# Kernel tuning notes

Hardware: AMD Instinct MI355X
Metric: run time of the kernel (lower is better)

The kernel has to match this reference:

```python
"""One layer of a hybrid autoregressive decoder trunk with parallel gated token mixers.

Layer (pre-norm, plain residual adds):
  n   = RMSNorm(h)
  one combined projection n @ w_in -> [q_A | k_A | v_A | q_B | k_B | v_B | gate_A | gate_B]
  A: LongNet-style dilated sliding-window attention (8 heads, partial rotary on the
     first quarter of head dims, theta=500000); each head attends under the three
     (window, dilation) patterns (128,1), (512,4), (2048,16) over keys gathered by
     stride, outputs combined by their softmax denominators.
  B: stick-breaking attention (8 heads, no positional encoding, strictly causal),
     swept in 128-query blocks.
  y = (sigmoid(gate_A) * (o_A @ w_up_a) + sigmoid(gate_B) * (o_B @ w_up_b)) @ w_out
  h = h + y
  h = h + MemoryCrossAttention(RMSNorm(h), RMSNorm(mem))   (4 heads, 256 memory tokens)
  h = h + SwiGLU(RMSNorm(h))
Final RMSNorm.

Inputs:  x (BATCH, SEQ, D_MODEL) f32, mem (BATCH, 256, D_MODEL) f32,
         positions (BATCH, SEQ) int32, per-layer weights stacked on a leading DEPTH axis.
Output:  (BATCH, SEQ, D_MODEL).
"""
import jax, jax.numpy as jnp
from jax import lax
import numpy as np

D_MODEL = 1024
BATCH = 16
SEQ = 2048
DEPTH = 1

HEAD_DIM = 64
N_HEADS_DIL = 8
N_HEADS_SB = 8
DIL_WIDTH = N_HEADS_DIL * HEAD_DIM
SB_WIDTH = N_HEADS_SB * HEAD_DIM
DIL_PATTERNS = ((128, 1), (512, 4), (2048, 16))
BLOCK = 128
ROPE_THETA = 500000.0
ROPE_DIM = HEAD_DIM // 4
N_MEM = 256
N_HEADS_MEM = 4
MEM_HEAD_DIM = 128
MEM_WIDTH = N_HEADS_MEM * MEM_HEAD_DIM
D_FF = -(-(8 * D_MODEL) // (3 * 256)) * 256
IN_COLS = 3 * DIL_WIDTH + 3 * SB_WIDTH + 2 * D_MODEL
RMS_EPS = 1e-6
MAX_POS_OFFSET = 1024


def _rmsnorm(x, g):
    xf = x.astype(jnp.float32)
    y = xf * lax.rsqrt(jnp.mean(xf * xf, axis=-1, keepdims=True) + RMS_EPS)
    return (y * g.astype(jnp.float32)).astype(x.dtype)


def _partial_rope(x, positions):
    half = ROPE_DIM // 2
    inv_freq = ROPE_THETA ** (-jnp.arange(half, dtype=jnp.float32) / half)
    ang = positions.astype(jnp.float32)[:, None, :, None] * inv_freq
    cos, sin = jnp.cos(ang), jnp.sin(ang)
    xf = x.astype(jnp.float32)
    x1, x2 = xf[..., :half], xf[..., half:ROPE_DIM]
    out = jnp.concatenate([x1 * cos - x2 * sin, x2 * cos + x1 * sin, xf[..., ROPE_DIM:]], axis=-1)
    return out.astype(x.dtype)


def _dilated_pattern(q, k, v, window, dilation):
    """Causal dilated sliding window: query t reads t - j*dilation, j = 0..window/dilation.
    Keys are gathered by stride: positions t = m*dilation + r form residue streams r,
    inside which this is a banded window of window/dilation previous keys plus self.
    Returns normalised output (B,H,S,hd) f32 and log softmax denominator (B,H,S) f32."""
    B, H, S, hd = q.shape
    L = S // dilation
    n_back = window // dilation
    C = BLOCK
    nb = -(-L // C)
    Lp = nb * C

    def to_stream(t):
        t = t.reshape(B, H, L, dilation, hd).transpose(0, 1, 3, 2, 4)
        t = jnp.pad(t, ((0, 0), (0, 0), (0, 0), (0, Lp - L), (0, 0)))
        return t.reshape(B, H, dilation, nb, C, hd)

    def with_prev(t):
        prev = jnp.pad(t, ((0, 0), (0, 0), (0, 0), (1, 0), (0, 0), (0, 0)))[:, :, :, :-1]
        return jnp.concatenate([prev, t], axis=4)

    qs = to_stream(q)
    kb = with_prev(to_stream(k))
    vb = with_prev(to_stream(v)).astype(jnp.float32)
    s = jnp.einsum('bhrnqd,bhrnkd->bhrnqk', qs, kb,
                   preferred_element_type=jnp.float32) * (hd ** -0.5)
    i = jnp.arange(C)[:, None]
    j = jnp.arange(2 * C)[None, :]
    dist = C + i - j
    band = (dist >= 0) & (dist <= n_back)
    in_cur = j >= C
    blk = jnp.arange(nb)[:, None, None]
    valid = band[None] & ((blk > 0) | in_cur[None])
    s = jnp.where(valid, s, -jnp.inf)
    m = jnp.max(s, axis=-1, keepdims=True)
    p = jnp.exp(s - m)
    den = jnp.sum(p, axis=-1)
    o = jnp.einsum('bhrnqk,bhrnkd->bhrnqd', p, vb) / den[..., None]
    lse = m[..., 0] + jnp.log(den)

    def from_stream(t):
        rest = t.shape[5:]
        t = t.reshape((B, H, dilation, Lp) + rest)[:, :, :, :L]
        t = jnp.moveaxis(t, 2, 3)
        return t.reshape((B, H, S) + rest)

    return from_stream(o), from_stream(lse)


def _dilated_attention(q, k, v):
    outs, lses = [], []
    for window, dilation in DIL_PATTERNS:
        o, lse = _dilated_pattern(q, k, v, window, dilation)
        outs.append(o)
        lses.append(lse)
    alpha = jax.nn.softmax(jnp.stack(lses, axis=0), axis=0)
    return jnp.einsum('gbhs,gbhsd->bhsd', alpha, jnp.stack(outs, axis=0))


def _stick_breaking(q, k, v):
    """A[t,s] = sigmoid(z_ts) * prod_{s<j<t} (1 - sigmoid(z_tj)), s < t; o_t = sum_s A[t,s] v_s."""
    B, H, S, hd = q.shape
    nb = S // BLOCK
    qb = q.reshape(B, H, nb, BLOCK, hd).transpose(2, 0, 1, 3, 4)
    vf = v.astype(jnp.float32)
    kpos = jnp.arange(S)

    def block(args):
        qi, bi = args
        z = jnp.einsum('bhqd,bhkd->bhqk', qi, k,
                       preferred_element_type=jnp.float32) * (hd ** -0.5)
        qpos = bi * BLOCK + jnp.arange(BLOCK)
        strict = kpos[None, :] < qpos[:, None]
        log1m = jnp.where(strict, jax.nn.log_sigmoid(-z), 0.0)
        between = lax.cumsum(log1m, axis=3, reverse=True) - log1m
        a = jnp.where(strict, jnp.exp(jax.nn.log_sigmoid(z) + between), 0.0)
        return jnp.einsum('bhqk,bhkd->bhqd', a, vf)

    o = lax.map(block, (qb, jnp.arange(nb)))
    return o.transpose(1, 2, 0, 3, 4).reshape(B, H, S, hd)


def _memory_attention(hn, mem_n, w_q, w_kv, w_o):
    B, S, _ = hn.shape
    q = (hn @ w_q).reshape(B, S, N_HEADS_MEM, MEM_HEAD_DIM)
    kv = mem_n @ w_kv
    k = kv[..., :MEM_WIDTH].reshape(B, N_MEM, N_HEADS_MEM, MEM_HEAD_DIM)
    v = kv[..., MEM_WIDTH:].reshape(B, N_MEM, N_HEADS_MEM, MEM_HEAD_DIM)
    s = jnp.einsum('bshd,bmhd->bhsm', q, k,
                   preferred_element_type=jnp.float32) * (MEM_HEAD_DIM ** -0.5)
    p = jax.nn.softmax(s, axis=-1)
    o = jnp.einsum('bhsm,bmhd->bshd', p, v.astype(jnp.float32))
    return o.reshape(B, S, MEM_WIDTH).astype(hn.dtype) @ w_o


def _swiglu(n, w_gate, w_up, w_down):
    return (jax.nn.silu(n @ w_gate) * (n @ w_up)) @ w_down


def setup_inputs(seed: int = 0) -> dict:
    key = jax.random.key(seed)
    ks = jax.random.split(key, 20)

    def w(k, shape):
        return jax.random.normal(k, shape, jnp.float32) * (shape[-2] ** -0.5)

    def gain(k, shape):
        return 1.0 + 0.01 * jax.random.normal(k, shape, jnp.float32)

    x = jax.random.normal(ks[0], (BATCH, SEQ, D_MODEL), jnp.float32)
    mem = jax.random.normal(ks[1], (BATCH, N_MEM, D_MODEL), jnp.float32)
    offs = jax.random.randint(ks[2], (BATCH, 1), 0, MAX_POS_OFFSET, dtype=jnp.int32)
    positions = offs + jnp.arange(SEQ, dtype=jnp.int32)[None, :]
    return {
        "x": x,
        "mem": mem,
        "positions": positions,
        "g_mix": gain(ks[3], (DEPTH, D_MODEL)),
        "w_in": w(ks[4], (DEPTH, D_MODEL, IN_COLS)),
        "w_up_a": w(ks[5], (DEPTH, DIL_WIDTH, D_MODEL)),
        "w_up_b": w(ks[6], (DEPTH, SB_WIDTH, D_MODEL)),
        "w_out": w(ks[7], (DEPTH, D_MODEL, D_MODEL)),
        "g_mem_q": gain(ks[8], (DEPTH, D_MODEL)),
        "g_mem_kv": gain(ks[9], (DEPTH, D_MODEL)),
        "w_q_mem": w(ks[10], (DEPTH, D_MODEL, MEM_WIDTH)),
        "w_kv_mem": w(ks[11], (DEPTH, D_MODEL, 2 * MEM_WIDTH)),
        "w_o_mem": w(ks[12], (DEPTH, MEM_WIDTH, D_MODEL)),
        "g_ffn": gain(ks[13], (DEPTH, D_MODEL)),
        "w_ffn_gate": w(ks[14], (DEPTH, D_MODEL, D_FF)),
        "w_ffn_up": w(ks[15], (DEPTH, D_MODEL, D_FF)),
        "w_ffn_down": w(ks[16], (DEPTH, D_FF, D_MODEL)),
        "g_final": gain(ks[17], (D_MODEL,)),
    }


def reference(x, mem, positions, g_mix, w_in, w_up_a, w_up_b, w_out, g_mem_q, g_mem_kv,
              w_q_mem, w_kv_mem, w_o_mem, g_ffn, w_ffn_gate, w_ffn_up, w_ffn_down, g_final):
    B, S, _ = x.shape
    split_at = list(np.cumsum([DIL_WIDTH, DIL_WIDTH, DIL_WIDTH,
                               SB_WIDTH, SB_WIDTH, SB_WIDTH, D_MODEL]))

    def heads(t, nh):
        return t.reshape(B, S, nh, HEAD_DIM).transpose(0, 2, 1, 3)

    def merge(t):
        return t.transpose(0, 2, 1, 3).reshape(B, S, -1).astype(x.dtype)

    h = x
    for l in range(DEPTH):
        n = _rmsnorm(h, g_mix[l])
        proj = n @ w_in[l]
        qa, ka, va, qb, kb, vb, gate_a, gate_b = jnp.split(proj, split_at, axis=-1)
        qa = _partial_rope(heads(qa, N_HEADS_DIL), positions)
        ka = _partial_rope(heads(ka, N_HEADS_DIL), positions)
        o_a = merge(_dilated_attention(qa, ka, heads(va, N_HEADS_DIL)))
        o_b = merge(_stick_breaking(heads(qb, N_HEADS_SB), heads(kb, N_HEADS_SB),
                                    heads(vb, N_HEADS_SB)))
        mixed = (jax.nn.sigmoid(gate_a) * (o_a @ w_up_a[l])
                 + jax.nn.sigmoid(gate_b) * (o_b @ w_up_b[l]))
        h = h + mixed @ w_out[l]
        h = h + _memory_attention(_rmsnorm(h, g_mem_q[l]), _rmsnorm(mem, g_mem_kv[l]),
                                  w_q_mem[l], w_kv_mem[l], w_o_mem[l])
        h = h + _swiglu(_rmsnorm(h, g_ffn[l]), w_ffn_gate[l], w_ffn_up[l], w_ffn_down[l])
    return _rmsnorm(h, g_final)
```

## Files before the change

### kernel.hip

```cpp
#include <hip/hip_runtime.h>
#include <hip/hip_cooperative_groups.h>
#include <cstdio>
namespace cg = cooperative_groups;

#define LAS __attribute__((address_space(3)))
typedef unsigned short bf16_t;
typedef short bf16x8 __attribute__((ext_vector_type(8)));
typedef float f32x4 __attribute__((ext_vector_type(4)));
typedef unsigned u32x4 __attribute__((ext_vector_type(4)));
typedef unsigned u32x2 __attribute__((ext_vector_type(2)));

constexpr int BATCH = 16, SEQ = 2048, DM = 1024, T = BATCH * SEQ;
constexpr int HD = 64, NHA = 8, NHB = 8;
constexpr int INC = 5120;
constexpr int C_QA = 0, C_KA = 512, C_VA = 1024, C_QB = 1536, C_KB = 2048, C_VB = 2560, C_GA = 3072, C_GB = 4096;
constexpr int NMEM = 256, MEMW = 512, DFF = 2816;
constexpr float EPS = 1e-6f;

constexpr size_t MiB = 1ull << 20;
constexpr size_t WS_WIN = 0, WS_WUPA = 10 * MiB, WS_WUPB = 11 * MiB, WS_WOUT = 12 * MiB, WS_WQM = 14 * MiB, WS_WKVM = 15 * MiB,
                 WS_WOM = 17 * MiB, WS_WGU = 18 * MiB, WS_WDN = 29 * MiB, WS_MEMN = 36 * MiB, WS_KVM = 44 * MiB,
                 WS_SS1 = 52 * MiB, WS_SS2 = 54 * MiB, WS_SS3 = 56 * MiB, WS_ROPE = 58 * MiB, WS_BAR = 60 * MiB;
constexpr size_t WS_R1 = 64 * MiB;
constexpr size_t WS_PROJ = 128 * MiB;
// ... 220 lines not shown
                const int row = row0 + ai * 128 + m * 16;
                const float rs = ss ? rstd_of(ss, row) : 1.f;
#pragma unroll
                for (int bj = 0; bj < 2; ++bj) {
                    f32x4 v0 = acc[ai][bj][m][0] * rs, v1 = acc[ai][bj][m][1] * rs;
                    if (sig) {
#pragma unroll
                        for (int j = 0; j < 4; ++j) { v0[j] = sigmoidf_(v0[j]); v1[j] = sigmoidf_(v1[j]); }
                    }
                    if (u.pn < rope_below && (wc & 1) == 0) {
                        f32x4 p0, p1;
#pragma unroll
                        for (int j = 0; j < 4; ++j) { p0[j] = __shfl_xor(v0[j], 16); p1[j] = __shfl_xor(v1[j], 16); }
                        if (fq < 2) {
                            const f32x4 c0 = *(const f32x4*)(rope + (size_t)row * 16), c1 = *(const f32x4*)(rope + (size_t)row * 16 + 4);
                            f32x4 s0 = *(const f32x4*)(rope + (size_t)row * 16 + 8), s1 = *(const f32x4*)(rope + (size_t)row * 16 + 12);
                            if (fq == 0) { s0 = -s0; s1 = -s1; }
                            v0 = v0 * c0 + p0 * s0; v1 = v1 * c1 + p1 * s1;
                        }
                    }
                    u32x4 o; o[0] = pk_bf16(v0[0], v0[1]); o[1] = pk_bf16(v0[2], v0[3]); o[2] = pk_bf16(v1[0], v1[1]); o[3] = pk_bf16(v1[2], v1[3]);
                    if (qkv_tiles > 0) {
                        const int col = col0 + bj * 128;
                        if (u.pn < qkv_tiles) *(u32x4*)(O + (size_t)(col >> 9) * ((size_t)T * 512) + ((size_t)((row >> 11) * 8 + ((col >> 6) & 7)) * SEQ + (row & (SEQ - 1))) * 64 + (col & 63)) = o;
                        else *(u32x4*)(gates + (size_t)row * 2048 + (col - 256 * qkv_tiles)) = o;
                    } else *(u32x4*)(O + (size_t)row * ldc + col0 + bj * 128) = o;
                }
            }
    }
};
struct EpiGate {
    static constexpr bool PERM = true, HAS_MID = true;
    const bf16_t* gates; bf16_t* O;
    __device__ __forceinline__ void mid(f32x4 (&acc)[2][2][4][2], const Unit& u, int wr, int wc, int fr, int fq) const {
        int row0 = u.pm * 256 + wr * 64 + fr, col0 = u.pn * 256 + wc * 32 + 8 * fq;
        asm volatile("" : "+v"(row0), "+v"(col0));
#pragma unroll
        for (int ai = 0; ai < 2; ++ai)
#pragma unroll
            for (int m = 0; m < 4; ++m) {
                const int row = row0 + ai * 128 + m * 16;
#pragma unroll
                for (int bj = 0; bj < 2; ++bj) {
                    const int col = col0 + bj * 128;
                    const u32x4 ga = *(const u32x4*)(gates + (size_t)row * 2048 + col), gb = *(const u32x4*)(gates + (size_t)row * 2048 + 1024 + col);
#pragma unroll
                    for (int q = 0; q < 4; ++q) {
                        const float a0 = bflo(ga[q]), a1 = bfhi(ga[q]), b0 = fmaxf(bflo(gb[q]), -60.f), b1 = fmaxf(bfhi(gb[q]), -60.f);
                        const float r0 = (1.f + __expf(-b0)) * __builtin_amdgcn_rcpf(1.f + __expf(-a0)), r1 = (1.f + __expf(-b1)) * __builtin_amdgcn_rcpf(1.f + __expf(-a1));
                        acc[ai][bj][m][q >> 1][(q & 1) * 2] *= r0; acc[ai][bj][m][q >> 1][(q & 1) * 2 + 1] *= r1;
                    }
                }
                __builtin_amdgcn_sched_barrier(0);
            }
    }
    __device__ __forceinline__ void operator()(const f32x4 (&acc)[2][2][4][2], const Unit& u, int wr, int wc, int fr, int fq) const {
        const int row0 = u.pm * 256 + wr * 64 + fr, col0 = u.pn * 256 + wc * 32 + 8 * fq;
#pragma unroll
        for (int ai = 0; ai < 2; ++ai)
#pragma unroll
            for (int m = 0; m < 4; ++m) {
                const int row = row0 + ai * 128 + m * 16;
#pragma unroll
                for (int bj = 0; bj < 2; ++bj) {
                    const int col = col0 + bj * 128;
                    const u32x4 gb = *(const u32x4*)(gates + (size_t)row * 2048 + 1024 + col);
                    float r[8];
#pragma unroll
                    for (int q = 0; q < 4; ++q) {
                        const float b0 = fmaxf(bflo(gb[q]), -60.f), b1 = fmaxf(bfhi(gb[q]), -60.f);
                        r[2 * q] = acc[ai][bj][m][q >> 1][(q & 1) * 2] * __builtin_amdgcn_rcpf(1.f + __expf(-b0));
                        r[2 * q + 1] = acc[ai][bj][m][q >> 1][(q & 1) * 2 + 1] * __builtin_amdgcn_rcpf(1.f + __expf(-b1));
                    }
                    u32x4 o; o[0] = pk_bf16(r[0], r[1]); o[1] = pk_bf16(r[2], r[3]); o[2] = pk_bf16(r[4], r[5]); o[3] = pk_bf16(r[6], r[7]);
                    *(u32x4*)(O + (size_t)row * DM + col) = o;
                }
            }
    }
};
struct EpiRes {
    static constexpr bool PERM = false, HAS_MID = false;
    const float* R; const bf16_t* Rb; float* H; bf16_t* Hb; float* SS;
    __device__ __forceinline__ void operator()(const f32x4 (&acc)[2][2][4][2], const Unit& u, int wr, int wc, int fr, int fq) const {
        const int row0 = u.pm * 256 + wr * 64 + fr, col0 = u.pn * 256 + wc * 32 + 4 * fq;
#pragma unroll
        for (int ai = 0; ai < 2; ++ai)
#pragma unroll
            for (int m = 0; m < 4; ++m) {
                const int row = row0 + ai * 128 + m * 16;
                float s = 0.f;
#pragma unroll
                for (int bj = 0; bj < 2; ++bj)
#pragma unroll
                    for (int n = 0; n < 2; ++n) {
                        const int col = col0 + bj * 128 + n * 16;
                        f32x4 rr;
                        if (R) rr = *(const f32x4*)(R + (size_t)row * DM + col);
                        else { const u32x2 rb = *(const u32x2*)(Rb + (size_t)row * DM + col); rr[0] = bflo(rb[0]); rr[1] = bfhi(rb[0]); rr[2] = bflo(rb[1]); rr[3] = bfhi(rb[1]); }
                        const f32x4 h = rr + acc[ai][bj][m][n];
                        if (H) *(f32x4*)(H + (size_t)row * DM + col) = h;
                        if (Hb) { u32x2 o; o[0] = pk_bf16(h[0], h[1]); o[1] = pk_bf16(h[2], h[3]); *(u32x2*)(Hb + (size_t)row * DM + col) = o; }
                        s += (h[0] * h[0] + h[1] * h[1]) + (h[2] * h[2] + h[3] * h[3]);
                    }
                s += __shfl_xor(s, 16); s += __shfl_xor(s, 32);
                if (fq == 0) SS[(size_t)row * 16 + u.pn * 4 + wc] = s;
            }
    }
};
struct EpiSwiGLU {
    static constexpr bool PERM = true, HAS_MID = false;
    bf16_t* O; const float* ss;
    __device__ __forceinline__ void operator()(const f32x4 (&acc)[2][2][4][2], const Unit& u, int wr, int wc, int fr, int fq) const {
        const int row0 = u.pm * 256 + wr * 64 + fr, col0 = u.pn * 128 + wc * 32 + 8 * fq;
#pragma unroll
        for (int ai = 0; ai < 2; ++ai)
#pragma unroll
            for (int m = 0; m < 4; ++m) {
                const int row = row0 + ai * 128 + m * 16;
                const float rs = rstd_of(ss, row);
                float r[8];
#pragma unroll
                for (int n = 0; n < 2; ++n)
#pragma unroll
                    for (int j = 0; j < 4; ++j) { const float gg = acc[ai][0][m][n][j] * rs, uu = acc[ai][1][m][n][j] * rs; r[n * 4 + j] = gg * sigmoidf_(gg) * uu; }
                u32x4 o; o[0] = pk_bf16(r[0], r[1]); o[1] = pk_bf16(r[2], r[3]); o[2] = pk_bf16(r[4], r[5]); o[3] = pk_bf16(r[6], r[7]);
                *(u32x4*)(O + (size_t)row * DFF + col0) = o;
            }
    }
};

struct Ctx { int tid, lane, wave, gw, ngw, gt, ngt; };

__device__ __forceinline__ void p_transpose(const Ctx& c, LAS unsigned char* lds, const float* W, bf16_t* Wt, int K, int N, const float* g, int mode, int& cursor, int ldw = 0, int koff = 0) {
    if (ldw == 0) ldw = K;
    LAS float* scr = (LAS float*)(lds + c.wave * 8704);
    const int nblk = N / 32, nitems = (K / 64) * nblk, lane = c.lane;
    int first = (c.gw - cursor % c.ngw + c.ngw) % c.ngw;
    for (int it = first; it < nitems; it += c.ngw) {
        const int kb = it / nblk, nb = it % nblk, k0 = 64 * kb, n0 = 32 * nb;
#pragma unroll 8
        for (int i = 0; i < 32; ++i) { const int kk = 2 * i + (lane >> 5); float v = W[(size_t)(k0 + kk) * N + n0 + (lane & 31)]; if (g) v *= g[k0 + kk]; scr[kk * 33 + (lane & 31)] = v; }
        asm volatile("s_waitcnt lgkmcnt(0)" ::: "memory");
        const int ch = lane & 7;
#pragma unroll
        for (int j = 0; j < 4; ++j) { const int n = (lane >> 3) + 8 * j; const LAS float* sp = scr + (8 * ch) * 33 + n;
            u32x4 o; o[0] = pk_bf16(sp[0], sp[33]); o[1] = pk_bf16(sp[2 * 33], sp[3 * 33]); o[2] = pk_bf16(sp[4 * 33], sp[5 * 33]); o[3] = pk_bf16(sp[6 * 33], sp[7 * 33]);
            const int nn = n0 + n, row = mode == 0 ? nn : (256 * (nn >> 7) + (nn & 127) + (mode == 2 ? 128 : 0));
            *(u32x4*)(Wt + (size_t)row * ldw + koff + k0 + 8 * ch) = o; }
        asm volatile("s_waitcnt lgkmcnt(0)" ::: "memory");
    }
    cursor += nitems;
}
__device__ __forceinline__ void p_rmsnorm_rows(const Ctx& c, const float* x, const float* g, bf16_t* out, int rows) {
    for (int r = c.gw; r < rows; r += c.ngw) {
        const f32x4* xr = (const f32x4*)(x + (size_t)r * DM) + c.lane;
        f32x4 v[4]; float s = 0.f;
#pragma unroll
        for (int j = 0; j < 4; ++j) { v[j] = xr[64 * j]; s += (v[j][0] * v[j][0] + v[j][1] * v[j][1]) + (v[j][2] * v[j][2] + v[j][3] * v[j][3]); }
        const float rs = rsqrtf(wave_sum(s) * (1.f / DM) + EPS);
#pragma unroll
        for (int j = 0; j < 4; ++j) {
            const f32x4 gg = ((const f32x4*)g)[c.lane + 64 * j];
            u32x2 o; o[0] = pk_bf16(v[j][0] * rs * gg[0], v[j][1] * rs * gg[1]); o[1] = pk_bf16(v[j][2] * rs * gg[2], v[j][3] * rs * gg[3]);
            ((u32x2*)(out + (size_t)r * DM))[c.lane + 64 * j] = o;
        }
    }
}
__device__ __forceinline__ void p_rope_table(const Ctx& c, const int* pos, float* tab) {
    for (int i = c.gt; i < T * 8; i += c.ngt) {
        const int tok = i >> 3, f = i & 7;
        const double inv = f == 0 ? 1.0 : f == 1 ? 0.19392274474868576 : f == 2 ? 0.03760603093086393 : f == 3 ? 0.007292664737217109 : f == 4 ? 0.001414213562373095 :
                           f == 5 ? 0.0002742481756762073 : f == 6 ? 5.318295896944988e-05 : 1.031338537721246e-05;
        const double rev = (double)pos[tok] * inv * 0.15915494309189535;
        const float fr = (float)(rev - rint(rev));
        tab[(size_t)tok * 16 + f] = __builtin_amdgcn_cosf(fr);
        tab[(size_t)tok * 16 + 8 + f] = __builtin_amdgcn_sinf(fr);
    }
}
__device__ __forceinline__ void p_final(const Ctx& c, float* out, const float* ss, const float* g) {
    for (int r = c.gw; r < T; r += c.ngw) {
        const float rs = rstd_of(ss, r);
        f32x4* xr = (f32x4*)(out + (size_t)r * DM) + c.lane;
#pragma unroll
        for (int j = 0; j < 4; ++j) { const f32x4 gg = ((const f32x4*)g)[c.lane + 64 * j]; f32x4 v = xr[64 * j]; v = v * rs * gg; xr[64 * j] = v; }
    }
}


typedef float f32x16 __attribute__((ext_vector_type(16)));
typedef short s16x4 __attribute__((ext_vector_type(4)));
#define MFMA32(a, b, c) __builtin_amdgcn_mfma_f32_32x32x16_bf16((a), (b), (c), 0, 0, 0)
constexpr int ATT_FLAG_OFF = 40960;
#ifndef ATT_DUP_A
#define ATT_DUP_A 0
#endif
#ifndef ATT_DUP_B
#define ATT_DUP_B 0
#endif
template <int MODE, int HDIM, int KT>
__device__ __forceinline__ void attn_item(LAS unsigned char* lds, const bf16_t* Qp, int ldq, const bf16_t* Kp, const bf16_t* Vp, int ldkv, bf16_t* Op, int ldo, int q0, int nkeys) {
    constexpr int KS = HDIM / 16, DD = HDIM / 32, KROW = HDIM * 2 + 16, VROW = KT * 2 + 8, NCH = HDIM / 8, PER = KT * NCH / 512, NSUB = KT / 32;
    static_assert(KT * KROW + HDIM * VROW + 128 <= ATT_FLAG_OFF, "attention LDS tiles overlap the flag words");
    int tid = threadIdx.x; asm volatile("" : "+v"(tid));
    const int lane = tid & 63, w = __builtin_amdgcn_readfirstlane(tid >> 6), r = lane & 31, hh = lane >> 5;
    const int tq0 = q0 + 32 * w, tq = tq0 + r;
    LAS unsigned char* Ks = lds; LAS unsigned char* Vt = lds + KT * KROW;
    LAS unsigned* flags = (LAS unsigned*)(lds + ATT_FLAG_OFF);
    bf16x8 Qf[KS];
#pragma unroll
    for (int ks = 0; ks < KS; ++ks) Qf[ks] = *(const bf16x8*)(Qp + (size_t)tq * ldq + 16 * ks + 8 * hh);
    f32x16 Oacc[DD];
#pragma unroll
    for (int dd = 0; dd < DD; ++dd)
#pragma unroll
        for (int i = 0; i < 16; ++i) Oacc[dd][i] = 0.f;
    float m = -INFINITY, l = 0.f, run = 0.f; unsigned done_w = 0u;
    float w8[8], u4[4], fgc[4], fbias = 0.f;
    if (MODE == 0) {
        const int cc = r & 15, e = cc & 3, f = cc >> 3; const bool act = (hh == ((cc >> 2) & 1)); const int c4 = r & 3;
#pragma unroll
        for (int i = 0; i < 8; ++i) { w8[i] = (act && (i & 3) == e && (i >> 2) == f) ? 1.f : 0.f; asm volatile("" : "+v"(w8[i])); }
        fbias = act ? 0.f : -INFINITY; asm volatile("" : "+v"(fbias));
#pragma unroll
        for (int j = 0; j < 4; ++j) { u4[j] = (j == c4) ? 1.f : 0.f; asm volatile("" : "+v"(u4[j])); }
#pragma unroll
        for (int g = 0; g < 4; ++g) { fgc[g] = (((r - 4 * hh - c4 - 8 * g) & 15) == 0) ? 2.f : 1.f; asm volatile("" : "+v"(fgc[g])); }
    }
    const int kt_hi = (MODE == 2) ? (nkeys / KT - 1) : ((q0 + 255) / KT);
    u32x4 kA[PER], vA[PER], kB[PER], vB[PER];
#define ATT_GLOAD(KR, VR, kt) do { _Pragma("unroll") for (int p_ = 0; p_ < PER; ++p_) { const int idx_ = tid + 512 * p_, key_ = idx_ / NCH, ch_ = idx_ % NCH; \
        KR[p_] = *(const u32x4*)(Kp + (size_t)(KT * (kt) + key_) * ldkv + ch_ * 8); VR[p_] = *(const u32x4*)(Vp + (size_t)(KT * (kt) + key_) * ldkv + ch_ * 8); } } while (0)
    auto stage = [&](const u32x4 (&KR)[PER], const u32x4 (&VR)[PER]) -> bool {
        if (MODE == 1 && lane == 0) flags[w] = done_w;
        __syncthreads();
#pragma unroll
        for (int p_ = 0; p_ < PER; ++p_) { const int idx_ = tid + 512 * p_, key_ = idx_ / NCH, ch_ = idx_ % NCH;
            *(LAS u32x4*)(Ks + key_ * KROW + ch_ * 16) = KR[p_];
#pragma unroll
            for (int j = 0; j < 8; ++j) *(LAS bf16_t*)(Vt + (ch_ * 8 + j) * VROW + ch_ * 8 + key_ * 2) = (bf16_t)((VR[p_][j >> 1] >> (16 * (j & 1))) & 0xffffu);
        }
        bool alldone = false;
        if (MODE == 1) { unsigned a = 1u;
#pragma unroll
            for (int i = 0; i < 8; ++i) a &= flags[i];
            alldone = a != 0u; }
        __syncthreads();
        return alldone;
    };
    auto compute = [&](int kt) {
#pragma unroll
        for (int sub = NSUB - 1; sub >= 0; --sub) {
            const int tk0 = KT * kt + 32 * sub;
            if (MODE != 2 && tk0 > tq0 + 31) continue;
            if (MODE == 1 && done_w) continue;
            f32x16 S;
#pragma unroll
            for (int i = 0; i < 16; ++i) S[i] = 0.f;
            bf16x8 kf[KS];
#pragma unroll
            for (int ks = 0; ks < KS; ++ks) kf[ks] = *(const LAS bf16x8*)(Ks + (32 * sub + r) * KROW + (16 * ks + 8 * hh) * 2);
            __builtin_amdgcn_sched_barrier(0);
#pragma unroll
            for (int ks = 0; ks < KS; ++ks) S = MFMA32(kf[ks], Qf[ks], S);
            s16x4 vlo[DD][2], vhi[DD][2];
#pragma unroll
            for (int dd = 0; dd < DD; ++dd)
#pragma unroll
                for (int s2 = 0; s2 < 2; ++s2) {
                    const LAS unsigned char* vp = Vt + (32 * dd + r) * VROW + (4 * dd + (r >> 3)) * 8 + (32 * sub + 16 * s2 + 4 * hh) * 2;
                    vlo[dd][s2] = *(const LAS s16x4*)vp; vhi[dd][s2] = *(const LAS s16x4*)(vp + 16);
                }
            __builtin_amdgcn_sched_barrier(0);
            const int dbase = tq - tk0 - 4 * hh;
            if (MODE == 0 || MODE == 2) {
                const float C = (MODE == 0 ? 0.125f : 0.08838834764831845f) * 1.4426950408889634f;
                const int D = tq0 - tk0;
                float alpha, ls = 0.f, mn;
                if (MODE == 0 && D >= 544) {
                    float s1 = S[0] * w8[0], s2 = S[8] * w8[0];
#pragma unroll
                    for (int i = 1; i < 8; ++i) { s1 = fmaf(S[i], w8[i], s1); s2 = fmaf(S[8 + i], w8[i], s2); }
                    const float v1 = fmaf(s1, C, fbias), v2 = fmaf(s2, C, fbias);
                    float mx = fmaxf(v1, v2); mx = fmaxf(mx, __shfl_xor(mx, 32));
                    mn = fmaxf(m, mx);
                    alpha = __builtin_amdgcn_exp2f(m - mn);
                    const float p1 = __builtin_amdgcn_exp2f(v1 - mn), p2 = __builtin_amdgcn_exp2f(v2 - mn);
                    ls = p1 + p2;
#pragma unroll
                    for (int i = 0; i < 8; ++i) { S[i] = w8[i] * p1; S[8 + i] = w8[i] * p2; }
                } else if (MODE == 0 && D >= 160 && D <= 480) {
                    float vg[4]; float mx = -INFINITY;
#pragma unroll
                    for (int g = 0; g < 4; ++g) { vg[g] = (fmaf(S[4 * g + 3], u4[3], fmaf(S[4 * g + 2], u4[2], fmaf(S[4 * g + 1], u4[1], S[4 * g] * u4[0])))) * C; mx = fmaxf(mx, vg[g]); }
                    mx = fmaxf(mx, __shfl_xor(mx, 32));
                    mn = fmaxf(m, mx);
                    alpha = __builtin_amdgcn_exp2f(m - mn);
#pragma unroll
                    for (int g = 0; g < 4; ++g) { const float pg = fgc[g] * __builtin_amdgcn_exp2f(vg[g] - mn); ls += pg;
#pragma unroll
                        for (int j = 0; j < 4; ++j) S[4 * g + j] = u4[j] * pg; }
                } else {
                    float fm[16]; float mx = -INFINITY;
#pragma unroll
                    for (int i = 0; i < 16; ++i) {
                        float v = S[i] * C;
                        if (MODE == 0) { const int d = dbase - ((i & 3) + 8 * (i >> 2));
                            int mult = (d <= 128 ? 1 : 0) + ((((d & 3) == 0) && d <= 512) ? 1 : 0) + (((d & 15) == 0) ? 1 : 0);
                            mult = d >= 0 ? mult : 0; fm[i] = (float)mult; v = mult > 0 ? v : -INFINITY; }
                        else fm[i] = 1.f;
                        S[i] = v; mx = fmaxf(mx, v);
                    }
                    mx = fmaxf(mx, __shfl_xor(mx, 32));
                    mn = fmaxf(m, mx); const float ms = (mn == -INFINITY) ? 0.f : mn;
                    alpha = __builtin_amdgcn_exp2f(m - ms);
#pragma unroll
                    for (int i = 0; i < 16; ++i) { const float p = fm[i] * __builtin_amdgcn_exp2f(S[i] - ms); S[i] = p; ls += p; }
                }
                l = l * alpha + ls; m = mn;
                if (!__all(alpha == 1.f)) {
#pragma unroll
                    for (int dd = 0; dd < DD; ++dd) Oacc[dd] = Oacc[dd] * alpha;
                }
            } else {
                float sp[16], ex[16], G[4], PG[4];
#pragma unroll
                for (int i = 0; i < 16; ++i) { const int d = dbase - ((i & 3) + 8 * (i >> 2)); const bool valid = d > 0;
                    const float z = S[i] * 0.125f; const float e = __expf(-fabsf(z)); const float spv = fmaxf(z, 0.f) + __logf(1.f + e);
                    sp[i] = valid ? spv : 0.f; S[i] = valid ? (z - spv) : -INFINITY; }
#pragma unroll
                for (int g = 0; g < 4; ++g) { ex[4 * g + 3] = 0.f; ex[4 * g + 2] = sp[4 * g + 3]; ex[4 * g + 1] = ex[4 * g + 2] + sp[4 * g + 2]; ex[4 * g] = ex[4 * g + 1] + sp[4 * g + 1]; G[g] = ex[4 * g] + sp[4 * g]; }
#pragma unroll
                for (int g = 0; g < 4; ++g) PG[g] = __shfl_xor(G[g], 32);
                float later[4]; float suf = 0.f;
#pragma unroll
                for (int g = 3; g >= 0; --g) { later[g] = suf + (hh == 0 ? PG[g] : 0.f); suf += G[g] + PG[g]; }
#pragma unroll
                for (int i = 0; i < 16; ++i) S[i] = __expf(S[i] - (run + later[i >> 2] + ex[i]));
                run += suf;
                done_w = __all(run > 104.f) ? 1u : 0u;
            }
            u32x4 pp0, pp1;
#pragma unroll
            for (int j = 0; j < 4; ++j) { pp0[j] = pk_bf16(S[2 * j], S[2 * j + 1]); pp1[j] = pk_bf16(S[8 + 2 * j], S[8 + 2 * j + 1]); }
            const bf16x8 P0 = __builtin_bit_cast(bf16x8, pp0), P1 = __builtin_bit_cast(bf16x8, pp1);
#pragma unroll
            for (int dd = 0; dd < DD; ++dd)
#pragma unroll
                for (int s2 = 0; s2 < 2; ++s2) {
                    const bf16x8 vf = __builtin_shufflevector(vlo[dd][s2], vhi[dd][s2], 0, 1, 2, 3, 4, 5, 6, 7);
                    Oacc[dd] = MFMA32(vf, s2 ? P1 : P0, Oacc[dd]);
                }
        }
    };
    ATT_GLOAD(kA, vA, kt_hi);
    if constexpr (MODE == 2) {
#pragma unroll 1
        for (int kt = kt_hi; kt >= 0; --kt) {
            stage(kA, vA);
            if (kt >= 1) ATT_GLOAD(kA, vA, kt - 1);
            compute(kt);
        }
    } else {
        if (kt_hi >= 1) ATT_GLOAD(kB, vB, kt_hi - 1);
#pragma unroll 1
        for (int kt = kt_hi; kt >= 0; kt -= 2) {
            if (stage(kA, vA)) break;
            if (kt >= 2) ATT_GLOAD(kA, vA, kt - 2);
            compute(kt);
            if (kt == 0) break;
            if (stage(kB, vB)) break;
            if (kt >= 3) ATT_GLOAD(kB, vB, kt - 3);
            compute(kt - 1);
        }
    }
#undef ATT_GLOAD
    float inv = 1.f;
    if (MODE != 1) { const float lt = l + __shfl_xor(l, 32); inv = 1.f / lt; }
#pragma unroll
    for (int dd = 0; dd < DD; ++dd)
#pragma unroll
        for (int g = 0; g < 4; ++g) {
            u32x2 o; o[0] = pk_bf16(Oacc[dd][4 * g] * inv, Oacc[dd][4 * g + 1] * inv); o[1] = pk_bf16(Oacc[dd][4 * g + 2] * inv, Oacc[dd][4 * g + 3] * inv);
            *(u32x2*)(Op + (size_t)tq * ldo + 32 * dd + 8 * g + 4 * hh) = o;
        }
}
__device__ __forceinline__ void p_attn_ab(LAS unsigned char* lds, const bf16_t* qkv, bf16_t* OA, bf16_t* OB) {
    constexpr size_t TS = (size_t)T * 512;
    for (int v = blockIdx.x; v < 256; v += gridDim.x) {
        const int bh = v >> 1, b = bh >> 3, h = bh & 7, par = v & 1;
        const bf16_t* base = qkv + (size_t)bh * SEQ * 64;
        for (int rep = 0; rep < 1 + ATT_DUP_A; ++rep)
        for (int k = 0; k < 4; ++k) { const int qb = (k == 0) ? 7 - par : (k == 1) ? par : (k == 2) ? 5 - par : 2 + par;
            attn_item<0, 64, 128>(lds, base, 64, base + TS, base + 2 * TS, 64, OA + (size_t)b * SEQ * 1024 + h * HD, 1024, qb * 256, SEQ); }
        for (int rep = 0; rep < 1 + ATT_DUP_B; ++rep)
        for (int k = 0; k < 4; ++k) { const int qb = (k == 0) ? 7 - par : (k == 1) ? par : (k == 2) ? 5 - par : 2 + par;
            attn_item<1, 64, 128>(lds, base + 3 * TS, 64, base + 4 * TS, base + 5 * TS, 64, OB + (size_t)b * SEQ * 1024 + h * HD, 1024, qb * 256, SEQ); }
    }
}
__device__ __forceinline__ void p_attn_mem(LAS unsigned char* lds, const bf16_t* qm, const bf16_t* kvm, bf16_t* om) {
    for (int it = blockIdx.x; it < BATCH * 4 * 8; it += gridDim.x) {
        const int qb = it & 7, h = (it >> 3) & 3, b = it >> 5;
        attn_item<2, 128, 64>(lds, qm + (size_t)b * SEQ * MEMW + h * 128, MEMW, kvm + (size_t)b * NMEM * 1024 + h * 128, kvm + (size_t)b * NMEM * 1024 + 512 + h * 128, 1024,
                          om + (size_t)b * SEQ * MEMW + h * 128, MEMW, qb * 256, NMEM);
    }
}

__device__ __forceinline__ bool sync_if(int k, cg::grid_group& grid, XcdBarrier& xb) {
    if (k == 1) { grid.sync(); xb = xcd_barrier_post(xb.bar, xb.st); }
    else if (k > 1) xcd_barrier(xb);
    asm volatile("" ::: "memory"); return true; }
constexpr int NPHASE = 13;
#ifndef NAIVE_AB
#define NAIVE_AB 0
#endif
#ifndef NAIVE_MEM
#define NAIVE_MEM 0
#endif
#ifndef ONLY
#define ONLY -1
#endif
#ifndef DUP_MASK
#define DUP_MASK 0
#endif
#define PHASE(k) if ((ONLY < 0 || ONLY == (k)) && ph_lo <= (k) && (k) < ph_hi) if (sync_if((k), grid, xb)) for (int rep_ = 0; rep_ < (((DUP_MASK >> (k)) & 1) ? 2 : 1); ++rep_)
__global__ __launch_bounds__(512, 2) void mega(Params p, int ph_lo, int ph_hi) {
    extern __shared__ __attribute__((aligned(16))) unsigned char shm[];
    LAS unsigned char* lds = (LAS unsigned char*)shm;
    cg::grid_group grid = cg::this_grid();
    Ctx c; c.tid = threadIdx.x; c.lane = c.tid & 63; c.wave = c.tid >> 6; c.gw = blockIdx.x * 8 + c.wave; c.ngw = gridDim.x * 8; c.gt = blockIdx.x * 512 + c.tid; c.ngt = gridDim.x * 512;
    unsigned char* ws = p.ws;
    bf16_t* Wt_in = (bf16_t*)(ws + WS_WIN); bf16_t* Wt_upa = (bf16_t*)(ws + WS_WUPA); bf16_t* Wt_upb = (bf16_t*)(ws + WS_WUPB); bf16_t* Wt_out = (bf16_t*)(ws + WS_WOUT);
    bf16_t* Wt_qm = (bf16_t*)(ws + WS_WQM); bf16_t* Wt_kvm = (bf16_t*)(ws + WS_WKVM); bf16_t* Wt_om = (bf16_t*)(ws + WS_WOM); bf16_t* Wt_gu = (bf16_t*)(ws + WS_WGU); bf16_t* Wt_dn = (bf16_t*)(ws + WS_WDN);
    bf16_t* memn = (bf16_t*)(ws + WS_MEMN); bf16_t* kvm = (bf16_t*)(ws + WS_KVM);
    float* ss1 = (float*)(ws + WS_SS1); float* ss2 = (float*)(ws + WS_SS2); float* ss3 = (float*)(ws + WS_SS3); float* rope = (float*)(ws + WS_ROPE);
    bf16_t* n1 = (bf16_t*)(ws + WS_R1); bf16_t* mixed = (bf16_t*)(ws + WS_R1); bf16_t* h2b = (bf16_t*)(ws + WS_R1);
    bf16_t* proj = (bf16_t*)(ws + WS_PROJ); bf16_t* gates = (bf16_t*)(ws + WS_PROJ + 192 * MiB);
    float* h1 = (float*)(ws + WS_H1); bf16_t* h1b = (bf16_t*)(ws + WS_H1B); bf16_t* qm = (bf16_t*)(ws + WS_QM); bf16_t* om = (bf16_t*)(ws + WS_OM);
    float* h2 = (float*)(ws + WS_H2); bf16_t* act = (bf16_t*)(ws + WS_ACT); bf16_t* OA = (bf16_t*)(ws + WS_OA); bf16_t* OB = (bf16_t*)(ws + WS_OA) + 512;
    float* m1 = p.out; unsigned* bar = (unsigned*)(ws + WS_BAR);
    volatile LAS unsigned* xst = (volatile LAS unsigned*)(lds + pg8::STAGE_BYTES);
    if (c.tid == 0) { xst[0] = 0u; xst[1] = 0u; }
    __syncthreads();
    XcdBarrier xb; xb.bar = bar; xb.x = 0u; xb.st = xst;
    pg8::StaticOrder S;
    {
        PHASE(0) {
            int cur = 0;
            p_transpose(c, lds, p.w_in, Wt_in, DM, INC, nullptr, 0, cur);
            p_transpose(c, lds, p.w_ffn_gate, Wt_gu, DM, DFF, p.g_ffn, 1, cur);
            p_transpose(c, lds, p.w_ffn_up, Wt_gu, DM, DFF, p.g_ffn, 2, cur);
            p_transpose(c, lds, p.w_ffn_down, Wt_dn, DFF, DM, nullptr, 0, cur);
            p_transpose(c, lds, p.w_up_a, Wt_upa, 512, DM, nullptr, 0, cur, 1024, 0);
            p_transpose(c, lds, p.w_up_b, Wt_upa, 512, DM, nullptr, 0, cur, 1024, 512);
            p_transpose(c, lds, p.w_out, Wt_out, DM, DM, nullptr, 0, cur);
            p_transpose(c, lds, p.w_q_mem, Wt_qm, DM, MEMW, p.g_mem_q, 0, cur);
            p_transpose(c, lds, p.w_kv_mem, Wt_kvm, DM, 2 * MEMW, nullptr, 0, cur);
            p_transpose(c, lds, p.w_o_mem, Wt_om, MEMW, DM, nullptr, 0, cur);
            p_rmsnorm_rows(c, p.x, p.g_mix, n1, T);
            p_rmsnorm_rows(c, p.mem, p.g_mem_kv, memn, BATCH * NMEM);
            p_rope_table(c, p.pos, rope);
            if (blockIdx.x == 0) for (int i = c.tid; i < XCD_BAR_WORDS; i += 512) bar[i] = 0u;
        }
        PHASE(1) {
            { Gemm g{n1, Wt_in, T, INC, DM}; EpiBf16 E{proj, INC, nullptr, 1 << 30, rope, 4, 12, gates};   S.init(g.M, g.N, gridDim.x, blockIdx.x); pg8::gemm_phase(lds, g, S, E); }
            { Gemm g{memn, Wt_kvm, BATCH * NMEM, 1024, DM}; EpiBf16 E{kvm, 1024, nullptr, 1 << 30, nullptr, 0, 0, nullptr}; S.init(g.M, g.N, gridDim.x, blockIdx.x); pg8::gemm_phase(lds, g, S, E); }
        }
        PHASE(3) {
            p_attn_ab(lds, proj, OA, OB);
        }
        PHASE(5) { Gemm g{OA, Wt_upa, T, DM, DM}; EpiGate E{gates, mixed}; S.init(g.M, g.N, gridDim.x, blockIdx.x); pg8::gemm_phase(lds, g, S, E); }
        PHASE(6) { Gemm g{mixed, Wt_out, T, DM, DM}; EpiRes E{p.x, nullptr, nullptr, h1b, ss1}; S.init(g.M, g.N, gridDim.x, blockIdx.x); pg8::gemm_phase(lds, g, S, E); }
        PHASE(7) { Gemm g{h1b, Wt_qm, T, MEMW, DM}; EpiBf16 E{qm, MEMW, ss1, 1 << 30, nullptr, 0, 0, nullptr}; S.init(g.M, g.N, gridDim.x, blockIdx.x); pg8::gemm_phase(lds, g, S, E); }
        PHASE(8) {
            p_attn_mem(lds, qm, kvm, om);
        }
        PHASE(9) { Gemm g{om, Wt_om, T, DM, MEMW}; EpiRes E{nullptr, h1b, nullptr, h2b, ss2}; S.init(g.M, g.N, gridDim.x, blockIdx.x); pg8::gemm_phase(lds, g, S, E); }
        PHASE(10) { Gemm g{h2b, Wt_gu, T, 2 * DFF, DM}; EpiSwiGLU E{act, ss2}; S.init(g.M, g.N, gridDim.x, blockIdx.x); pg8::gemm_phase(lds, g, S, E); }
        PHASE(11) { Gemm g{act, Wt_dn, T, DM, DFF}; EpiRes E{nullptr, h2b, p.out, nullptr, ss3}; S.init(g.M, g.N, gridDim.x, blockIdx.x); pg8::gemm_phase(lds, g, S, E); }
        PHASE(12) p_final(c, p.out, ss3, p.g_final);
    }
}

constexpr int LDS_BYTES = pg8::STAGE_BYTES + 16;
#ifndef ONE_LAUNCH
#define ONE_LAUNCH 1
#endif
extern "C" void kernel_launch(void* const* d_in, const int* in_sizes, int n_in, void* d_out, int out_size, void* d_ws, size_t ws_size, hipStream_t stream) {
    static int grid = 0;
    if (grid == 0) {
        if (n_in != 18 || out_size != T * DM || ws_size < WS_END) { fprintf(stderr, "kernel_launch: unexpected shapes (n_in %d out %d ws %zu)\n", n_in, out_size, ws_size); grid = -1; return; }
        int dev = 0, cus = 0, per_cu = 0;
        (void)hipGetDevice(&dev); (void)hipDeviceGetAttribute(&cus, hipDeviceAttributeMultiprocessorCount, dev);
// ... 22 lines not shown
```

Baseline: 1.757 ms.

## Recast stick-breaking in product form, add near-diagonal dilated fast path, pair norm rows

Stick-breaking attention now keeps a running product of sigmoid complements computed with exp2/rcp, instead of log-space softplus sums that needed exp and log per element. Dilated attention gains a fast path for near-diagonal tiles (D 32..96) that uses precomputed pattern multiplicities instead of computing the mask per element. RMSNorm and the final-norm loops now handle two rows per iteration with hoisted gamma loads, for more memory-level parallelism. The product form risks underflow and precision differences, handled with clamping and a 1e-30 early-exit threshold.

```diff
diff --git a/kernel.hip b/kernel.hip
--- a/kernel.hip
+++ b/kernel.hip
@@ -396,17 +396,24 @@
     cursor += nitems;
 }
 __device__ __forceinline__ void p_rmsnorm_rows(const Ctx& c, const float* x, const float* g, bf16_t* out, int rows) {
-    for (int r = c.gw; r < rows; r += c.ngw) {
-        const f32x4* xr = (const f32x4*)(x + (size_t)r * DM) + c.lane;
-        f32x4 v[4]; float s = 0.f;
-#pragma unroll
-        for (int j = 0; j < 4; ++j) { v[j] = xr[64 * j]; s += (v[j][0] * v[j][0] + v[j][1] * v[j][1]) + (v[j][2] * v[j][2] + v[j][3] * v[j][3]); }
-        const float rs = rsqrtf(wave_sum(s) * (1.f / DM) + EPS);
+    f32x4 gg[4];
+#pragma unroll
+    for (int j = 0; j < 4; ++j) gg[j] = ((const f32x4*)g)[c.lane + 64 * j];
+    for (int r0 = c.gw; r0 < rows; r0 += 2 * c.ngw) {
+        const int r1 = r0 + c.ngw; const bool has1 = r1 < rows; const int r1c = has1 ? r1 : r0;
+        const f32x4* xa = (const f32x4*)(x + (size_t)r0 * DM) + c.lane; const f32x4* xb = (const f32x4*)(x + (size_t)r1c * DM) + c.lane;
+        f32x4 va[4], vb[4]; float sa = 0.f, sb = 0.f;
+#pragma unroll
+        for (int j = 0; j < 4; ++j) { va[j] = xa[64 * j]; vb[j] = xb[64 * j]; }
+#pragma unroll
+        for (int j = 0; j < 4; ++j) { sa += (va[j][0] * va[j][0] + va[j][1] * va[j][1]) + (va[j][2] * va[j][2] + va[j][3] * va[j][3]); sb += (vb[j][0] * vb[j][0] + vb[j][1] * vb[j][1]) + (vb[j][2] * vb[j][2] + vb[j][3] * vb[j][3]); }
+        const float ra = rsqrtf(wave_sum(sa) * (1.f / DM) + EPS), rb = rsqrtf(wave_sum(sb) * (1.f / DM) + EPS);
 #pragma unroll
         for (int j = 0; j < 4; ++j) {
-            const f32x4 gg = ((const f32x4*)g)[c.lane + 64 * j];
-            u32x2 o; o[0] = pk_bf16(v[j][0] * rs * gg[0], v[j][1] * rs * gg[1]); o[1] = pk_bf16(v[j][2] * rs * gg[2], v[j][3] * rs * gg[3]);
-            ((u32x2*)(out + (size_t)r * DM))[c.lane + 64 * j] = o;
+            u32x2 o; o[0] = pk_bf16(va[j][0] * ra * gg[j][0], va[j][1] * ra * gg[j][1]); o[1] = pk_bf16(va[j][2] * ra * gg[j][2], va[j][3] * ra * gg[j][3]);
+            ((u32x2*)(out + (size_t)r0 * DM))[c.lane + 64 * j] = o;
+            if (has1) { u32x2 q; q[0] = pk_bf16(vb[j][0] * rb * gg[j][0], vb[j][1] * rb * gg[j][1]); q[1] = pk_bf16(vb[j][2] * rb * gg[j][2], vb[j][3] * rb * gg[j][3]);
+                ((u32x2*)(out + (size_t)r1 * DM))[c.lane + 64 * j] = q; }
         }
     }
 }
@@ -422,14 +429,20 @@
     }
 }
 __device__ __forceinline__ void p_final(const Ctx& c, float* out, const float* ss, const float* g) {
-    for (int r = c.gw; r < T; r += c.ngw) {
-        const float rs = rstd_of(ss, r);
-        f32x4* xr = (f32x4*)(out + (size_t)r * DM) + c.lane;
-#pragma unroll
-        for (int j = 0; j < 4; ++j) { const f32x4 gg = ((const f32x4*)g)[c.lane + 64 * j]; f32x4 v = xr[64 * j]; v = v * rs * gg; xr[64 * j] = v; }
-    }
-}
-
+    f32x4 gg[4];
+#pragma unroll
+    for (int j = 0; j < 4; ++j) gg[j] = ((const f32x4*)g)[c.lane + 64 * j];
+    for (int r0 = c.gw; r0 < T; r0 += 2 * c.ngw) {
+        const int r1 = r0 + c.ngw; const bool has1 = r1 < T; const int r1c = has1 ? r1 : r0;
+        f32x4* xa = (f32x4*)(out + (size_t)r0 * DM) + c.lane; f32x4* xb = (f32x4*)(out + (size_t)r1c * DM) + c.lane;
+        f32x4 va[4], vb[4];
+#pragma unroll
+        for (int j = 0; j < 4; ++j) { va[j] = xa[64 * j]; vb[j] = xb[64 * j]; }
+        const float ra = rstd_of(ss, r0), rb = rstd_of(ss, r1c);
+#pragma unroll
+        for (int j = 0; j < 4; ++j) { xa[64 * j] = va[j] * ra * gg[j]; if (has1) xb[64 * j] = vb[j] * rb * gg[j]; }
+    }
+}
 
 typedef float f32x16 __attribute__((ext_vector_type(16)));
 typedef short s16x4 __attribute__((ext_vector_type(4)));
@@ -458,8 +471,8 @@
     for (int dd = 0; dd < DD; ++dd)
 #pragma unroll
         for (int i = 0; i < 16; ++i) Oacc[dd][i] = 0.f;
-    float m = -INFINITY, l = 0.f, run = 0.f; unsigned done_w = 0u;
-    float w8[8], u4[4], fgc[4], fbias = 0.f;
+    float m = -INFINITY, l = 0.f, run = (MODE == 1) ? 1.f : 0.f; unsigned done_w = 0u;
+    float w8[8], u4[4], fgc[4], fmn[16], fbias = 0.f;
     if (MODE == 0) {
         const int cc = r & 15, e = cc & 3, f = cc >> 3; const bool act = (hh == ((cc >> 2) & 1)); const int c4 = r & 3;
 #pragma unroll
@@ -469,6 +482,8 @@
         for (int j = 0; j < 4; ++j) { u4[j] = (j == c4) ? 1.f : 0.f; asm volatile("" : "+v"(u4[j])); }
 #pragma unroll
         for (int g = 0; g < 4; ++g) { fgc[g] = (((r - 4 * hh - c4 - 8 * g) & 15) == 0) ? 2.f : 1.f; asm volatile("" : "+v"(fgc[g])); }
+#pragma unroll
+        for (int i = 0; i < 16; ++i) { const int dm = (r - 4 * hh - ((i & 3) + 8 * (i >> 2))) & 15; fmn[i] = 1.f + ((dm & 3) == 0 ? 1.f : 0.f) + (dm == 0 ? 1.f : 0.f); asm volatile("" : "+v"(fmn[i])); }
     }
     const int kt_hi = (MODE == 2) ? (nkeys / KT - 1) : ((q0 + 255) / KT);
     u32x4 kA[PER], vA[PER], kB[PER], vB[PER];
@@ -516,9 +531,9 @@
                 }
             __builtin_amdgcn_sched_barrier(0);
             const int dbase = tq - tk0 - 4 * hh;
+            const int D = tq0 - tk0;
             if (MODE == 0 || MODE == 2) {
                 const float C = (MODE == 0 ? 0.125f : 0.08838834764831845f) * 1.4426950408889634f;
-                const int D = tq0 - tk0;
                 float alpha, ls = 0.f, mn;
                 if (MODE == 0 && D >= 544) {
                     float s1 = S[0] * w8[0], s2 = S[8] * w8[0];
@@ -543,6 +558,15 @@
                     for (int g = 0; g < 4; ++g) { const float pg = fgc[g] * __builtin_amdgcn_exp2f(vg[g] - mn); ls += pg;
 #pragma unroll
                         for (int j = 0; j < 4; ++j) S[4 * g + j] = u4[j] * pg; }
+                } else if (MODE == 0 && D >= 32 && D <= 96) {
+                    float mx = -INFINITY;
+#pragma unroll
+                    for (int i = 0; i < 16; ++i) { S[i] = S[i] * C; mx = fmaxf(mx, S[i]); }
+                    mx = fmaxf(mx, __shfl_xor(mx, 32));
+                    mn = fmaxf(m, mx);
+                    alpha = __builtin_amdgcn_exp2f(m - mn);
+#pragma unroll
+                    for (int i = 0; i < 16; ++i) { const float p = fmn[i] * __builtin_amdgcn_exp2f(S[i] - mn); S[i] = p; ls += p; }
                 } else {
                     float fm[16]; float mx = -INFINITY;
 #pragma unroll
@@ -566,22 +590,29 @@
                     for (int dd = 0; dd < DD; ++dd) Oacc[dd] = Oacc[dd] * alpha;
                 }
             } else {
-                float sp[16], ex[16], G[4], PG[4];
-#pragma unroll
-                for (int i = 0; i < 16; ++i) { const int d = dbase - ((i & 3) + 8 * (i >> 2)); const bool valid = d > 0;
-                    const float z = S[i] * 0.125f; const float e = __expf(-fabsf(z)); const float spv = fmaxf(z, 0.f) + __logf(1.f + e);
-                    sp[i] = valid ? spv : 0.f; S[i] = valid ? (z - spv) : -INFINITY; }
-#pragma unroll
-                for (int g = 0; g < 4; ++g) { ex[4 * g + 3] = 0.f; ex[4 * g + 2] = sp[4 * g + 3]; ex[4 * g + 1] = ex[4 * g + 2] + sp[4 * g + 2]; ex[4 * g] = ex[4 * g + 1] + sp[4 * g + 1]; G[g] = ex[4 * g] + sp[4 * g]; }
+                float om[16], ex[16], G[4], PG[4];
+                if (D < 32) {
+#pragma unroll
+                    for (int i = 0; i < 16; ++i) { const int d = dbase - ((i & 3) + 8 * (i >> 2)); const bool valid = d > 0;
+                        const float x = fminf(fmaxf(S[i] * (0.125f * 1.4426950408889634f), -115.f), 115.f); const float e = __builtin_amdgcn_exp2f(x); const float o1 = __builtin_amdgcn_rcpf(1.f + e);
+                        om[i] = valid ? o1 : 1.f; S[i] = valid ? e * o1 : 0.f; }
+                } else {
+#pragma unroll
+                    for (int i = 0; i < 16; ++i) {
+                        const float x = fminf(fmaxf(S[i] * (0.125f * 1.4426950408889634f), -115.f), 115.f); const float e = __builtin_amdgcn_exp2f(x); const float o1 = __builtin_amdgcn_rcpf(1.f + e);
+                        om[i] = o1; S[i] = e * o1; }
+                }
+#pragma unroll
+                for (int g = 0; g < 4; ++g) { ex[4 * g + 3] = 1.f; ex[4 * g + 2] = om[4 * g + 3]; ex[4 * g + 1] = ex[4 * g + 2] * om[4 * g + 2]; ex[4 * g] = ex[4 * g + 1] * om[4 * g + 1]; G[g] = ex[4 * g] * om[4 * g]; }
 #pragma unroll
                 for (int g = 0; g < 4; ++g) PG[g] = __shfl_xor(G[g], 32);
-                float later[4]; float suf = 0.f;
-#pragma unroll
-                for (int g = 3; g >= 0; --g) { later[g] = suf + (hh == 0 ? PG[g] : 0.f); suf += G[g] + PG[g]; }
-#pragma unroll
-                for (int i = 0; i < 16; ++i) S[i] = __expf(S[i] - (run + later[i >> 2] + ex[i]));
-                run += suf;
-                done_w = __all(run > 104.f) ? 1u : 0u;
+                float suf = run;
+#pragma unroll
+                for (int g = 3; g >= 0; --g) { const float lat = suf * (hh == 0 ? PG[g] : 1.f);
+                    S[4 * g + 3] = S[4 * g + 3] * lat; S[4 * g + 2] = S[4 * g + 2] * (lat * ex[4 * g + 2]); S[4 * g + 1] = S[4 * g + 1] * (lat * ex[4 * g + 1]); S[4 * g] = S[4 * g] * (lat * ex[4 * g]);
+                    suf *= G[g] * PG[g]; }
+                run = suf;
+                done_w = __all(run < 1e-30f) ? 1u : 0u;
             }
             u32x4 pp0, pp1;
 #pragma unroll
```

Measured after the change: 1.700 ms. -3.2%, faster.
